# Kernel tuning notes

Measured on AMD Instinct MI355X. Metric: run time of the kernel, lower is better.

Reference implementation:

```python
import math
import jax, jax.numpy as jnp
from jax import lax

D_MODEL = 1024
BATCH = 8
SEQ = 2048
DEPTH = 4

N_MIXERS = 4
N_A = (DEPTH + 3) // 4
N_B = (DEPTH + 2) // 4
N_C = (DEPTH + 1) // 4
N_D = DEPTH // 4
EPS = 1e-6
NEG_INF = -1e30

SSM_WIDTH = D_MODEL
SSM_GROUP = 16
SSM_GROUPS = SSM_WIDTH // SSM_GROUP
SSM_STATE = 64
DT_MIN = 1e-3
DT_MAX = 1e-1

HEAD_DIM = 64
SWA_HEADS = D_MODEL // HEAD_DIM
SWA_KV_HEADS = SWA_HEADS // 8
SWA_WIDTH = SWA_HEADS * HEAD_DIM
WINDOW = 128

REL_BUCKETS = 32
REL_MAX_DIST = 128

MLA_HEADS = 16
MLA_NOPE = 64
MLA_ROPE = 32
MLA_V = 64
MLA_KV_RANK = 256
MLA_Q_RANK = 768
MLA_WIDTH = MLA_HEADS * MLA_V
ROPE_BASE = 10000.0
Q_BLOCK = 128

SGU_WIDTH = D_MODEL
SGU_CHUNK = 128
SGU_GROUPS = 16
SGU_GROUP_DIM = SGU_WIDTH // SGU_GROUPS


def rmsnorm(x, g):
    xf = x.astype(jnp.float32)
    y = xf * lax.rsqrt(jnp.mean(xf * xf, axis=-1, keepdims=True) + EPS)
    return (y * g.astype(jnp.float32)).astype(x.dtype)


def layernorm(x, g, b):
    xf = x.astype(jnp.float32)
    mu = jnp.mean(xf, axis=-1, keepdims=True)
    var = jnp.mean(jnp.square(xf - mu), axis=-1, keepdims=True)
    y = (xf - mu) * lax.rsqrt(var + EPS) * g.astype(jnp.float32) + b.astype(jnp.float32)
    return y.astype(x.dtype)


def _ssm_combine(left, right):
    a1r, a1i, b1r, b1i = left
    a2r, a2i, b2r, b2i = right
    return (a2r * a1r - a2i * a1i,
            a2r * a1i + a2i * a1r,
            a2r * b1r - a2i * b1i + b2r,
            a2r * b1i + a2i * b1r + b2i)


def s5_mixer(u, lam_re, lam_im, log_dt, b_re, b_im, c_re, c_im, d_skip, w_glu, b_glu):
    f32 = jnp.float32
    bsz, L, _ = u.shape
    ug = u.astype(f32).reshape(bsz, L, SSM_GROUPS, SSM_GROUP)
    lr = lam_re.astype(f32)
    li = lam_im.astype(f32)
    dt = jnp.exp(log_dt.astype(f32))[:, None]
    mag = jnp.exp(lr * dt)
    ab_re = mag * jnp.cos(li * dt)
    ab_im = mag * jnp.sin(li * dt)
    den = lr * lr + li * li
    nr = ab_re - 1.0
    f_re = (nr * lr + ab_im * li) / den
    f_im = (ab_im * lr - nr * li) / den
    br = b_re.astype(f32)
    bi = b_im.astype(f32)
    bb_re = f_re[..., None] * br - f_im[..., None] * bi
    bb_im = f_re[..., None] * bi + f_im[..., None] * br
    bu_re = jnp.einsum('blgh,gph->blgp', ug, bb_re)
    bu_im = jnp.einsum('blgh,gph->blgp', ug, bb_im)
    a_re = jnp.broadcast_to(ab_re, (1, L) + ab_re.shape)
    a_im = jnp.broadcast_to(ab_im, (1, L) + ab_im.shape)
    _, _, s_re, s_im = lax.associative_scan(_ssm_combine, (a_re, a_im, bu_re, bu_im), axis=1)
    y = (jnp.einsum('blgp,ghp->blgh', s_re, c_re.astype(f32))
         - jnp.einsum('blgp,ghp->blgh', s_im, c_im.astype(f32)))
    y = y.reshape(bsz, L, SSM_WIDTH) + d_skip.astype(f32) * u.astype(f32)
    y = jax.nn.gelu(y).astype(u.dtype)
    return y * jax.nn.sigmoid(y @ w_glu + b_glu)


def s5_branch(h, w_in, lam_re, lam_im, log_dt, b_re, b_im, c_re, c_im, d_skip, w_glu, b_glu, w_out):
    u, z = jnp.split(h @ w_in, [SSM_WIDTH], axis=-1)
    y = s5_mixer(u, lam_re, lam_im, log_dt, b_re, b_im, c_re, c_im, d_skip, w_glu, b_glu)
    return (y * jax.nn.silu(z)) @ w_out


def t5_bucket(dist):
    max_exact = REL_BUCKETS // 2
    dist_f = jnp.maximum(dist, 1).astype(jnp.float32)
    large = max_exact + (jnp.log(dist_f / max_exact) / math.log(REL_MAX_DIST / max_exact)
                         * (REL_BUCKETS - max_exact)).astype(jnp.int32)
    large = jnp.minimum(large, REL_BUCKETS - 1)
    return jnp.where(dist < max_exact, dist, large)


def sliding_window_attention(q, k, v, sinks, rel_bias):
    bsz, L = q.shape[0], q.shape[1]
    nb = L // WINDOW
    grp = SWA_HEADS // SWA_KV_HEADS
    qb = q.reshape(bsz, nb, WINDOW, SWA_KV_HEADS, grp, HEAD_DIM)

    def band(t):
        prev = jnp.pad(t, ((0, 0), (WINDOW, 0), (0, 0), (0, 0)))[:, :L]
        shp = (bsz, nb, WINDOW, SWA_KV_HEADS, HEAD_DIM)
        return jnp.concatenate([prev.reshape(shp), t.reshape(shp)], axis=2)

    kb = band(k)
    vb = band(v)
    s = jnp.einsum('bnqhgd,bnkhd->bnhgqk', qb, kb).astype(jnp.float32) * (HEAD_DIM ** -0.5)
    qi = jnp.arange(WINDOW)[:, None]
    kj = jnp.arange(2 * WINDOW)[None, :]
    dist = qi + WINDOW - kj
    blk = jnp.arange(nb)[:, None, None]
    valid = (dist >= 0) & (dist < WINDOW) & (blk * WINDOW + kj - WINDOW >= 0)
    bias = rel_bias[t5_bucket(jnp.maximum(dist, 0))]
    bias = jnp.transpose(bias, (2, 0, 1)).reshape(SWA_KV_HEADS, grp, WINDOW, 2 * WINDOW).astype(jnp.float32)
    s = jnp.where(valid[None, :, None, None], s + bias, NEG_INF)
    sink = jnp.broadcast_to(sinks.astype(jnp.float32).reshape(SWA_KV_HEADS, grp, 1, 1), s.shape[:-1] + (1,))
    p = jax.nn.softmax(jnp.concatenate([s, sink], axis=-1), axis=-1)[..., :-1]
    o = jnp.einsum('bnhgqk,bnkhd->bnqhgd', p.astype(v.dtype), vb)
    return o.reshape(bsz, L, SWA_WIDTH)


def swa_branch(h, w_in, sinks, w_out, rel_bias):
    bsz, L, _ = h.shape
    kv_w = SWA_KV_HEADS * HEAD_DIM
    q, k, v, z = jnp.split(h @ w_in, [SWA_WIDTH, SWA_WIDTH + kv_w, SWA_WIDTH + 2 * kv_w], axis=-1)
    q = q.reshape(bsz, L, SWA_HEADS, HEAD_DIM)
    k = k.reshape(bsz, L, SWA_KV_HEADS, HEAD_DIM)
    v = v.reshape(bsz, L, SWA_KV_HEADS, HEAD_DIM)
    o = sliding_window_attention(q, k, v, sinks, rel_bias)
    return (o * jax.nn.silu(z)) @ w_out


def rope_tables(L):
    inv = ROPE_BASE ** (-jnp.arange(0, MLA_ROPE, 2, dtype=jnp.float32) / MLA_ROPE)
    ang = jnp.arange(L, dtype=jnp.float32)[:, None] * inv[None, :]
    return jnp.cos(ang), jnp.sin(ang)


def apply_rope(x, cos, sin):
    xf = x.astype(jnp.float32)
    x1, x2 = jnp.split(xf, 2, axis=-1)
    return jnp.concatenate([x1 * cos - x2 * sin, x2 * cos + x1 * sin], axis=-1).astype(x.dtype)


def causal_block_attention(q, k, v):
    bsz, L, H, dk = q.shape
    nb = L // Q_BLOCK
    scale = dk ** -0.5
    qb = q.reshape(bsz, nb, Q_BLOCK, H, dk).transpose(1, 0, 2, 3, 4)
    kpos = jnp.arange(L)

    def one_block(args):
        qi, n = args
        s = jnp.einsum('bqhd,bkhd->bhqk', qi, k).astype(jnp.float32) * scale
        qpos = n * Q_BLOCK + jnp.arange(Q_BLOCK)
        s = jnp.where(kpos[None, :] <= qpos[:, None], s, NEG_INF)
        p = jax.nn.softmax(s, axis=-1).astype(v.dtype)
        return jnp.einsum('bhqk,bkhd->bqhd', p, v)

    o = lax.map(one_block, (qb, jnp.arange(nb)))
    return o.transpose(1, 0, 2, 3, 4).reshape(bsz, L, H, v.shape[-1])


def mla_branch(h, w_in, q_norm, kv_norm, w_uq, w_ukv, w_out):
    bsz, L, _ = h.shape
    c_q, c_kv, k_rope, z = jnp.split(
        h @ w_in, [MLA_Q_RANK, MLA_Q_RANK + MLA_KV_RANK, MLA_Q_RANK + MLA_KV_RANK + MLA_ROPE], axis=-1)
    q = (rmsnorm(c_q, q_norm) @ w_uq).reshape(bsz, L, MLA_HEADS, MLA_NOPE + MLA_ROPE)
    kv = (rmsnorm(c_kv, kv_norm) @ w_ukv).reshape(bsz, L, MLA_HEADS, MLA_NOPE + MLA_V)
    cos, sin = rope_tables(L)
    q = jnp.concatenate([q[..., :MLA_NOPE], apply_rope(q[..., MLA_NOPE:], cos[:, None], sin[:, None])], axis=-1)
    k_rope = apply_rope(k_rope, cos, sin)
    k = jnp.concatenate([kv[..., :MLA_NOPE],
                         jnp.broadcast_to(k_rope[:, :, None, :], (bsz, L, MLA_HEADS, MLA_ROPE))], axis=-1)
    o = causal_block_attention(q, k, kv[..., MLA_NOPE:])
    return (o.reshape(bsz, L, MLA_WIDTH) * jax.nn.silu(z)) @ w_out


def sgu_branch(h, w_in, ln_g, ln_b, w_s, b_s, w_out):
    bsz, L, _ = h.shape
    uv, z = jnp.split(h @ w_in, [2 * SGU_WIDTH], axis=-1)
    u, v = jnp.split(jax.nn.gelu(uv), 2, axis=-1)
    v = layernorm(v, ln_g, ln_b).reshape(bsz, L // SGU_CHUNK, SGU_CHUNK, SGU_GROUPS, SGU_GROUP_DIM)
    tril = jnp.tril(jnp.ones((SGU_CHUNK, SGU_CHUNK), dtype=bool))
    w = jnp.where(tril[None], w_s, 0.0)
    s = jnp.einsum('gts,bnsgc->bntgc', w, v) + b_s.T[:, :, None]
    s = s.reshape(bsz, L, SGU_WIDTH)
    return (u * s * jax.nn.silu(z)) @ w_out


def setup_inputs(seed: int = 0) -> dict:
    key = jax.random.key(seed)
    ks = iter(jax.random.split(key, 40))
    f32 = jnp.float32

    def nrm(shape, scale):
        return jax.random.normal(next(ks), shape, f32) * scale

    x = nrm((BATCH, SEQ, D_MODEL), 1.0)
    pre_norm = 1.0 + nrm((DEPTH, D_MODEL), 0.05)
    post_norm = 1.0 + nrm((DEPTH, D_MODEL), 0.05)
    rel_bias = nrm((REL_BUCKETS, SWA_HEADS), 0.5)
    a_w_in = nrm((N_A, D_MODEL, 2 * SSM_WIDTH), D_MODEL ** -0.5)
    n_idx = jnp.arange(SSM_STATE, dtype=f32)
    a_lam_re = -0.5 + nrm((N_A, SSM_GROUPS, SSM_STATE), 0.01)
    a_lam_im = jnp.pi * n_idx + nrm((N_A, SSM_GROUPS, SSM_STATE), 0.01)
    a_log_dt = jax.random.uniform(next(ks), (N_A, SSM_GROUPS), f32, math.log(DT_MIN), math.log(DT_MAX))
    a_b_re = nrm((N_A, SSM_GROUPS, SSM_STATE, SSM_GROUP), (2 * SSM_GROUP) ** -0.5)
    a_b_im = nrm((N_A, SSM_GROUPS, SSM_STATE, SSM_GROUP), (2 * SSM_GROUP) ** -0.5)
    a_c_re = nrm((N_A, SSM_GROUPS, SSM_GROUP, SSM_STATE), SSM_STATE ** -0.5)
    a_c_im = nrm((N_A, SSM_GROUPS, SSM_GROUP, SSM_STATE), SSM_STATE ** -0.5)
    a_d = nrm((N_A, SSM_WIDTH), 1.0)
    a_w_glu = nrm((N_A, SSM_WIDTH, SSM_WIDTH), SSM_WIDTH ** -0.5)
    a_b_glu = nrm((N_A, SSM_WIDTH), 0.02)
    a_w_out = nrm((N_A, SSM_WIDTH, D_MODEL), SSM_WIDTH ** -0.5)
    b_w_in = nrm((N_B, D_MODEL, 2 * SWA_WIDTH + 2 * SWA_KV_HEADS * HEAD_DIM), D_MODEL ** -0.5)
    b_sinks = nrm((N_B, SWA_HEADS), 1.0)
    b_w_out = nrm((N_B, SWA_WIDTH, D_MODEL), SWA_WIDTH ** -0.5)
    c_w_in = nrm((N_C, D_MODEL, MLA_Q_RANK + MLA_KV_RANK + MLA_ROPE + MLA_WIDTH), D_MODEL ** -0.5)
# ... rest of the reference not shown
```

## Files before the change

kernel.hip:

```cpp
#include <hip/hip_runtime.h>
#include <cstdio>
#include <cstdint>

#define LAS __attribute__((address_space(3)))
#define GAS __attribute__((address_space(1)))
typedef unsigned short bf16;
typedef short bf16x8 __attribute__((ext_vector_type(8)));
typedef short bf16x4 __attribute__((ext_vector_type(4)));
typedef float f32x4 __attribute__((ext_vector_type(4)));
typedef float f32x2 __attribute__((ext_vector_type(2)));
typedef float f32x16 __attribute__((ext_vector_type(16)));
typedef unsigned u32x4 __attribute__((ext_vector_type(4)));
typedef unsigned u32x2 __attribute__((ext_vector_type(2)));

#ifndef MK_ONE_LAUNCH
#define MK_ONE_LAUNCH 1
#endif

constexpr int BATCH = 8, SEQ = 2048, DM = 1024, MTOK = BATCH * SEQ;
constexpr float EPS = 1e-6f;
constexpr float LOG2E = 1.4426950408889634f;
constexpr int NWAVES = 8, NTHREADS = 512;

__device__ __forceinline__ unsigned cvt_pk_bf16(float lo, float hi) { unsigned r; asm volatile("v_cvt_pk_bf16_f32 %0, %1, %2" : "=v"(r) : "v"(lo), "v"(hi)); return r; }
// ... 432 lines not shown
                for (int n = 0; n < 2; ++n) {
                    const int rl = ai * 128 + wr * 64 + m * 16 + fr, c = wc * 32 + n * 16 + 4 * fq;
                    const f32x4 v = sel ? acc[ai][1][m][n] : acc[ai][0][m][n];
                    *(LAS f32x4*)(T + rl * 128 + c) = v;
                }
        __syncthreads();
        const int tid = wid * 64 + lane;
        if (tid < 256) {
            const int bl = tid >> 6, p = tid & 63;
            const float are = a32[(g * 64 + p) * 2], aim = a32[(g * 64 + p) * 2 + 1];
            float sre = 0.f, sim = 0.f;
            bf16* dst = A2 + ((size_t)(g * 512 + (rm * 4 + bl) * 64)) * 640 + 512 + p;
            const LAS float* src = T + (bl * 64) * 128 + p;
            for (int c = 0; c < 64; ++c) {
                dst[(size_t)c * 640] = f2bf(sre); dst[(size_t)c * 640 + 64] = f2bf(sim);
                const float xre = src[c * 128], xim = src[c * 128 + 64];
                const float nre = are * sre - aim * sim + xre, nim = are * sim + aim * sre + xim;
                sre = nre; sim = nim;
            }
        }
        __syncthreads();
    }
};
struct OrderS5a { int vcu, G; __device__ bool next(int i, pg8::Unit& u) const { const int L = i * G + vcu; if (L >= 128) return false; const int g = L >> 1; u.pm = 2 * g + (L & 1); u.pn = g >> 1; return true; } };
struct OrderS5b { int vcu, G; __device__ bool next(int i, pg8::Unit& u) const { const int L = i * G + vcu; if (L >= 256) return false; const int g = L >> 2; u.pm = 2 * g + ((L >> 1) & 1); u.pn = 2 * g + (L & 1); return true; } };

struct TItem { const float* W; const float* gain; bf16* WT; int ldw, K, src_col0, dst_row0, kb; };
__device__ __forceinline__ void titem_load(const TItem& t, int lane, f32x4 (&w)[8], float (&gv)[8]) {
    const int k0 = 64 * t.kb, c4 = (lane & 7) * 4, kr = lane >> 3;
#pragma unroll
    for (int i = 0; i < 8; ++i) { w[i] = *(const f32x4*)(t.W + (size_t)(k0 + kr + 8 * i) * t.ldw + t.src_col0 + c4); gv[i] = t.gain ? t.gain[k0 + kr + 8 * i] : 1.f; }
}
__device__ __forceinline__ void titem_store(const TItem& t, int lane, const f32x4 (&w)[8], const float (&gv)[8], LAS float* scr) {
    const int k0 = 64 * t.kb, c4 = (lane & 7) * 4, kr = lane >> 3;
#pragma unroll
    for (int i = 0; i < 8; ++i) { LAS float* d = scr + (kr + 8 * i) * 33 + c4; d[0] = w[i].x * gv[i]; d[1] = w[i].y * gv[i]; d[2] = w[i].z * gv[i]; d[3] = w[i].w * gv[i]; }
    asm volatile("s_waitcnt lgkmcnt(0)" ::: "memory");
    const int c = lane & 7;
#pragma unroll
    for (int j = 0; j < 4; ++j) { const int n = (lane >> 3) + 8 * j; const LAS float* s = scr + (8 * c) * 33 + n;
        u32x4 o; o.x = cvt_pk_bf16(s[0 * 33], s[1 * 33]); o.y = cvt_pk_bf16(s[2 * 33], s[3 * 33]); o.z = cvt_pk_bf16(s[4 * 33], s[5 * 33]); o.w = cvt_pk_bf16(s[6 * 33], s[7 * 33]);
        *(u32x4*)(t.WT + (size_t)(t.dst_row0 + n) * t.K + k0 + 8 * c) = o; }
    asm volatile("s_waitcnt lgkmcnt(0)" ::: "memory");
}
__device__ __forceinline__ void rms_rows2_to_bf16(const float* xa, const float* xb, bf16* oa, bf16* ob, int lane) {
    const f32x4* xr0 = (const f32x4*)xa + lane; const f32x4* xr1 = (const f32x4*)xb + lane;
// ... 8 lines not shown
    for (int j = 0; j < 4; ++j) { u32x2 q; q.x = cvt_pk_bf16(v[j].x * r, v[j].y * r); q.y = cvt_pk_bf16(v[j].z * r, v[j].w * r); o8[64 * j] = q;
        u32x2 q2; q2.x = cvt_pk_bf16(w[j].x * r2, w[j].y * r2); q2.y = cvt_pk_bf16(w[j].z * r2, w[j].w * r2); p8[64 * j] = q2; }
}

constexpr int NI0 = 16 * 64, NI1 = 16 * 32, NI3 = 16 * 72, NI5 = 16 * 64, NI6 = 16, NI7 = 12 * 48, NI8 = 4 * 64, NI10 = 16 * 96;
constexpr int NITEMS = NI0 + NI1 * 2 + NI3 + NI1 + NI5 + NI6 + NI7 + NI8 + NI1 + NI10 + NI1;
__device__ __forceinline__ TItem titem_decode(const __attribute__((address_space(4))) Args& a, unsigned char* ws, int r) {
    TItem t;
#define TI(W_, LDW_, K_, SC_, G_, WT_, DR_, KB_) do { t.W = (W_); t.ldw = (LDW_); t.K = (K_); t.src_col0 = (SC_); t.gain = (G_); t.WT = (bf16*)(ws + (WT_)); t.dst_row0 = (DR_); t.kb = (KB_); return t; } while (0)
    if (r < NI0) { const int nb = 64, kb = r / nb, n0 = (r % nb) * 32; TI(a.in[4], 2048, 1024, n0, a.in[1], W_A_IN, n0, kb); } r -= NI0;
    if (r < NI1) { const int nb = 32, kb = r / nb, n0 = (r % nb) * 32; TI(a.in[13], 1024, 1024, n0, nullptr, W_A_GLU, n0, kb); } r -= NI1;
    if (r < NI1) { const int nb = 32, kb = r / nb, n0 = (r % nb) * 32; TI(a.in[15], 1024, 1024, n0, nullptr, W_A_OUT, n0, kb); } r -= NI1;
    if (r < NI3) { const int nb = 72, kb = r / nb, n0 = (r % nb) * 32; TI(a.in[16], 2304, 1024, n0, a.in[1] + 1024, W_B_IN, n0, kb); } r -= NI3;
    if (r < NI1) { const int nb = 32, kb = r / nb, n0 = (r % nb) * 32; TI(a.in[18], 1024, 1024, n0, nullptr, W_B_OUT, n0, kb); } r -= NI1;
    if (r < NI5) { const int nb = 64, kb = r / nb, n0 = (r % nb) * 32; TI(a.in[19], 2080, 1024, n0 < 1024 ? n0 : n0 + 32, a.in[1] + 2048, W_C_IN, n0, kb); } r -= NI5;
    if (r < NI6) { TI(a.in[19], 2080, 1024, 1024, a.in[1] + 2048, W_C_ROPE, 0, r); } r -= NI6;
    if (r < NI7) { const int nb = 48, kb = r / nb, n0 = (r % nb) * 32; TI(a.in[22], 1536, 768, n0, a.in[20], W_C_UQ, n0, kb); } r -= NI7;
    if (r < NI8) { const int nb = 64, kb = r / nb, n0 = (r % nb) * 32; const int sc = n0 < 1024 ? (n0 >> 6) * 128 + (n0 & 63) : ((n0 - 1024) >> 6) * 128 + 64 + (n0 & 63); TI(a.in[23], 2048, 256, sc, a.in[21], W_C_UKV, n0, kb); } r -= NI8;
    if (r < NI1) { const int nb = 32, kb = r / nb, n0 = (r % nb) * 32; TI(a.in[24], 1024, 1024, n0, nullptr, W_C_OUT, n0, kb); } r -= NI1;
    if (r < NI10) { const int nb = 96, kb = r / nb, n0 = (r % nb) * 32; TI(a.in[25], 3072, 1024, n0, a.in[1] + 3072, W_D_IN, n0, kb); } r -= NI10;
    { const int nb = 32, kb = r / nb, n0 = (r % nb) * 32; TI(a.in[30], 1024, 1024, n0, nullptr, W_D_OUT, n0, kb); }
#undef TI
}
__device__ __forceinline__ void prologue(const __attribute__((address_space(4))) Args* ap_, const Ctx& C) {
    const __attribute__((address_space(4))) Args& a = *ap_;
    unsigned char* ws = a.ws;
    LAS float* scr = (LAS float*)(C.lds + C.wave * 16384);
    const int gw = C.vcu * NWAVES + C.wave, NGW = C.G * NWAVES;
    for (int it = gw; it < NITEMS; it += 2 * NGW) {
        const TItem t0 = titem_decode(a, ws, it);
        const bool two = (it + NGW) < NITEMS;
        const TItem t1 = titem_decode(a, ws, two ? it + NGW : it);
        f32x4 w0[8], w1[8]; float g0[8], g1[8];
        titem_load(t0, C.lane, w0, g0); titem_load(t1, C.lane, w1, g1);
        titem_store(t0, C.lane, w0, g0, scr);
        if (two) titem_store(t1, C.lane, w1, g1, scr);
    }
}
__device__ __forceinline__ void prologue_tables(const __attribute__((address_space(4))) Args* ap_, const Ctx& C) {
    const __attribute__((address_space(4))) Args& a = *ap_;
    unsigned char* ws = a.ws;
    const int gw = C.vcu * NWAVES + C.wave, NGW = C.G * NWAVES;
    for (int m = gw; m < MTOK; m += 2 * NGW) { const int m2 = (m + NGW < MTOK) ? m + NGW : m;
        rms_rows2_to_bf16(a.in[0] + (size_t)m * 1024, a.in[0] + (size_t)m2 * 1024, (bf16*)(ws + WS_XN) + (size_t)m * 1024, (bf16*)(ws + WS_XN) + (size_t)m2 * 1024, C.lane); }
    {
        const int gt = C.vcu * NTHREADS + C.tid, NGT = C.G * NTHREADS;
        float* rc = (float*)(ws + TAB_ROPE); float* rsn = rc + 2048 * 16;
        for (int i = gt; i < 2048 * 16; i += NGT) {
            const int pos = i >> 4, j = i & 15;
            const float inv = exp2f(-(float)(2 * j) * (13.287712379549449f / 32.f));
            const float ang = (float)pos * inv;
            rc[i] = cosf(ang); rsn[i] = sinf(ang);
        }
        float* bt = (float*)(ws + TAB_BIAS);
// ... 239 lines not shown
            f32x16 o0 = {0.f,0.f,0.f,0.f,0.f,0.f,0.f,0.f,0.f,0.f,0.f,0.f,0.f,0.f,0.f,0.f}, o1 = o0;
#pragma unroll
            for (int t = 0; t < 5; ++t)
#pragma unroll
                for (int s = 0; s < 2; ++s) {
                    const bf16x8 pf = pack_p(st[t], s);
                    const bf16x8 v0 = ld_vt(Vs + r * SW_VP + 32 * t + 16 * s + 4 * hi), v1 = ld_vt(Vs + (32 + r) * SW_VP + 32 * t + 16 * s + 4 * hi);
                    o0 = MFMA32(v0, pf, o0); o1 = MFMA32(v1, pf, o1);
                }
            const float inv = fast_rcp(l);
#pragma unroll
            for (int i4 = 0; i4 < 4; ++i4) {
                const u32x2 z0 = zg[i4], z1 = zg[4 + i4];
                u32x2 w0, w1;
                w0.x = cvt_pk_bf16(o0[4 * i4 + 0] * inv * bf_lo(z0.x), o0[4 * i4 + 1] * inv * bf_hi(z0.x)); w0.y = cvt_pk_bf16(o0[4 * i4 + 2] * inv * bf_lo(z0.y), o0[4 * i4 + 3] * inv * bf_hi(z0.y));
                w1.x = cvt_pk_bf16(o1[4 * i4 + 0] * inv * bf_lo(z1.x), o1[4 * i4 + 1] * inv * bf_hi(z1.x)); w1.y = cvt_pk_bf16(o1[4 * i4 + 2] * inv * bf_lo(z1.y), o1[4 * i4 + 3] * inv * bf_hi(z1.y));
                st8(GT + ob + 8 * i4, w0); st8(GT + ob + 32 + 8 * i4, w1);
            }
        }
    }
    __syncthreads();
}

constexpr int ML_KP = 104, ML_VP = 72;
__device__ __forceinline__ void mla_phase(const Ctx& C, const bf16* Q, const bf16* KN, const bf16* KR, const bf16* V, const bf16* Z, const float* ssq, const float* rcos, const float* rsin, bf16* GT) {
    LAS bf16* Kb = (LAS bf16*)C.lds;
    LAS bf16* Vb = Kb + 2 * 64 * ML_KP;
    const int r = C.lane & 31, hi = C.lane >> 5;
    const int skey = C.tid >> 3, sch = C.tid & 7;
    const int rkey = (C.tid >> 2) & 63, rch = C.tid & 3;
    for (int ui = 0; ui < 4; ++ui) {
        for (int base = C.vcu; base < 256; base += C.G) {
        const int bh = base >> 1, b = bh >> 4, hh = bh & 15;
        int qb;
        if ((base & 1) == 0) qb = (ui == 0) ? 7 : (ui == 1) ? 0 : (ui == 2) ? 6 : 1; else qb = (ui == 0) ? 5 : (ui == 1) ? 2 : (ui == 2) ? 4 : 3;
        const int q0w = qb * 256 + C.wave * 32;
        const int ntiles = 4 * (qb + 1);
        bf16x8 qf[6];
        { const int qrow = b * 2048 + q0w + r;
          const bf16* qp = Q + (size_t)qrow * 1536 + hh * 96 + 8 * hi;
          u32x4 qraw[6];
#pragma unroll
          for (int s = 0; s < 6; ++s) qraw[s] = ld16(qp + 16 * s);
          float ss = 0.f;
#pragma unroll
          for (int t = 0; t < 12; ++t) ss += ssq[(size_t)(hi * 12 + t) * MTOK + qrow];
          ss += __shfl_xor(ss, 32);
          const float qs = rsqrtf(ss * (1.f / 768.f) + EPS) * QS_MLA;
          const float* cp = rcos + (q0w + r) * 16 + 8 * hi; const float* sp = rsin + (q0w + r) * 16 + 8 * hi;
          const f32x4 c0 = *(const f32x4*)cp, c1 = *(const f32x4*)(cp + 4), s0v = *(const f32x4*)sp, s1v = *(const f32x4*)(sp + 4);
          float f4[8], f5[8]; unpack8(qraw[4], f4); unpack8(qraw[5], f5);
#pragma unroll
          for (int j = 0; j < 8; ++j) { const float cc = j < 4 ? c0[j] : c1[j - 4], sn = j < 4 ? s0v[j] : s1v[j - 4]; const float x1 = f4[j], x2 = f5[j]; f4[j] = (x1 * cc - x2 * sn) * qs; f5[j] = (x2 * cc + x1 * sn) * qs; }
#pragma unroll
          for (int s = 0; s < 4; ++s) { float f[8]; unpack8(qraw[s], f);
#pragma unroll
              for (int j = 0; j < 8; ++j) f[j] *= qs;
              qf[s] = __builtin_bit_cast(bf16x8, pack8(f)); }
          qf[4] = __builtin_bit_cast(bf16x8, pack8(f4)); qf[5] = __builtin_bit_cast(bf16x8, pack8(f5)); }
        float mrun = -1e30f, lrun = 0.f;
        f32x16 o0 = {0.f,0.f,0.f,0.f,0.f,0.f,0.f,0.f,0.f,0.f,0.f,0.f,0.f,0.f,0.f,0.f}, o1 = o0;
        const bf16* knp = KN + (size_t)(b * 2048 + skey) * 1024 + hh * 64 + sch * 8;
        const bf16* vp  = V  + (size_t)(b * 2048 + skey) * 1024 + hh * 64 + sch * 8;
        const bf16* krp = KR + (size_t)(b * 2048 + rkey) * 32 + rch * 8;
        u32x4 gk = ld16(knp), gv = ld16(vp), gr = {0u, 0u, 0u, 0u};
        if (C.tid < 256) gr = ld16(krp);
        for (int t = 0; t < ntiles; ++t) {
            const int bb = t & 1;
            LAS bf16* Kl = Kb + bb * 64 * ML_KP; LAS bf16* Vl = Vb + bb * 64 * ML_VP;
            *(LAS u32x4*)(Kl + skey * ML_KP + sch * 8) = gk;
            if (C.tid < 256) *(LAS u32x4*)(Kl + rkey * ML_KP + 64 + rch * 8) = gr;
            { LAS bf16* vd = Vl + (sch * 8) * ML_VP + skey;
              vd[0 * ML_VP] = (bf16)(gv.x & 0xffff); vd[1 * ML_VP] = (bf16)(gv.x >> 16); vd[2 * ML_VP] = (bf16)(gv.y & 0xffff); vd[3 * ML_VP] = (bf16)(gv.y >> 16);
              vd[4 * ML_VP] = (bf16)(gv.z & 0xffff); vd[5 * ML_VP] = (bf16)(gv.z >> 16); vd[6 * ML_VP] = (bf16)(gv.w & 0xffff); vd[7 * ML_VP] = (bf16)(gv.w >> 16); }
            __syncthreads();
            if (t + 1 < ntiles) { const size_t adv = (size_t)(t + 1) * 64; gk = ld16(knp + adv * 1024); gv = ld16(vp + adv * 1024); if (C.tid < 256) gr = ld16(krp + adv * 32); }
            const int k0 = t * 64;
            if (k0 <= q0w + 31) {
                f32x16 s0 = {0.f,0.f,0.f,0.f,0.f,0.f,0.f,0.f,0.f,0.f,0.f,0.f,0.f,0.f,0.f,0.f}, s1 = s0;
#pragma unroll
                for (int s = 0; s < 6; ++s) {
                    const bf16x8 k0f = *(const LAS bf16x8*)(Kl + r * ML_KP + 16 * s + 8 * hi), k1f = *(const LAS bf16x8*)(Kl + (32 + r) * ML_KP + 16 * s + 8 * hi);
                    s0 = MFMA32(k0f, qf[s], s0); s1 = MFMA32(k1f, qf[s], s1);
                }
                if (k0 + 63 > q0w) {
                    const int qpos = q0w + r;
#pragma unroll
                    for (int i = 0; i < 16; ++i) { const int kp = k0 + crow(i, hi); if (kp > qpos) s0[i] = -1e30f; if (kp + 32 > qpos) s1[i] = -1e30f; }
                }
                float tm = s0[0];
#pragma unroll
                for (int i = 1; i < 16; ++i) tm = fmaxf(tm, s0[i]);
#pragma unroll
                for (int i = 0; i < 16; ++i) tm = fmaxf(tm, s1[i]);
                tm = fmaxf(tm, __shfl_xor(tm, 32));
                const float mn = fmaxf(mrun, tm), alpha = fast_exp2(mrun - mn);
                mrun = mn;
                float ps = 0.f;
#pragma unroll
                for (int i = 0; i < 16; ++i) { s0[i] = fast_exp2(s0[i] - mn); s1[i] = fast_exp2(s1[i] - mn); ps += s0[i] + s1[i]; }
                lrun = lrun * alpha + ps;
#pragma unroll
                for (int i = 0; i < 16; ++i) { o0[i] *= alpha; o1[i] *= alpha; }
#pragma unroll
                for (int s = 0; s < 2; ++s) {
                    const bf16x8 p0 = pack_p(s0, s), p1 = pack_p(s1, s);
                    const bf16x8 va0 = ld_vt(Vl + r * ML_VP + 16 * s + 4 * hi), va1 = ld_vt(Vl + (32 + r) * ML_VP + 16 * s + 4 * hi);
                    const bf16x8 vb0 = ld_vt(Vl + r * ML_VP + 32 + 16 * s + 4 * hi), vb1 = ld_vt(Vl + (32 + r) * ML_VP + 32 + 16 * s + 4 * hi);
                    o0 = MFMA32(va0, p0, o0); o1 = MFMA32(va1, p0, o1);
                    o0 = MFMA32(vb0, p1, o0); o1 = MFMA32(vb1, p1, o1);
                }
            }
        }
        const float lt = lrun + __shfl_xor(lrun, 32);
        const float inv = fast_rcp(lt);
        const size_t ob = (size_t)(b * 2048 + q0w + r) * 1024 + hh * 64 + 4 * hi;
#pragma unroll
        for (int i4 = 0; i4 < 4; ++i4) {
            const u32x2 z0 = *(const u32x2*)(Z + ob + 8 * i4), z1 = *(const u32x2*)(Z + ob + 32 + 8 * i4);
            u32x2 w0, w1;
            w0.x = cvt_pk_bf16(o0[4 * i4 + 0] * inv * bf_lo(z0.x), o0[4 * i4 + 1] * inv * bf_hi(z0.x)); w0.y = cvt_pk_bf16(o0[4 * i4 + 2] * inv * bf_lo(z0.y), o0[4 * i4 + 3] * inv * bf_hi(z0.y));
            w1.x = cvt_pk_bf16(o1[4 * i4 + 0] * inv * bf_lo(z1.x), o1[4 * i4 + 1] * inv * bf_hi(z1.x)); w1.y = cvt_pk_bf16(o1[4 * i4 + 2] * inv * bf_lo(z1.y), o1[4 * i4 + 3] * inv * bf_hi(z1.y));
            st8(GT + ob + 8 * i4, w0); st8(GT + ob + 32 + 8 * i4, w1);
        }
        }
    }
    __syncthreads();
}

constexpr int SG_WP = 136, SG_NP = 136;
__device__ __forceinline__ void sgu_phase(const Ctx& C, const bf16* U, const bf16* Vv, const bf16* Z, const float* ssum, const float* ssq, const float* lng, const float* lnb,
                                          const bf16* wsb, const float* bs_, bf16* GT) {
    LAS bf16* Wl = (LAS bf16*)C.lds;
    LAS bf16* Vn = Wl + 128 * SG_WP;
    LAS float* St = (LAS float*)(Vn + 64 * SG_NP);
    LAS float* Pp = St + 256;
    const int r = C.lane & 31, hi = C.lane >> 5;
    const int ct = C.wave & 1, tt = C.wave >> 1;
    for (int item = C.vcu; item < 256; item += C.G) {
        const int bn = item >> 1, gh = item & 1, b = bn >> 4, n = bn & 15;
        const int tok0 = b * 2048 + n * 128;
        __syncthreads();
// ... 76 lines not shown
#define PH_MASK 0xFFFFFFu
#endif
#ifndef REP_MASK
#define REP_MASK 0u
#endif
#define RUNS(k) ((((REP_MASK) >> (k)) & 1u) ? 2 : 1)
__global__ void __launch_bounds__(NTHREADS, 2) hybrid_fwd(Args args) {
    extern __shared__ __attribute__((aligned(16))) unsigned char lds_raw[];
    Ctx C;
    C.lds = (LAS unsigned char*)lds_raw;
    C.tid = threadIdx.x; C.lane = C.tid & 63; C.wave = __builtin_amdgcn_readfirstlane(C.tid >> 6);
    C.G = gridDim.x; { const int bx = blockIdx.x; C.vcu = (C.G % 8 == 0) ? (bx % 8) * (C.G / 8) + bx / 8 : bx; }
    volatile LAS unsigned* MISC = (volatile LAS unsigned*)(C.lds + LDSCTL_OFF);
    for (int u = C.tid; u < (LDS_BYTES - LDSCTL_OFF) / 4; u += NTHREADS) ((LAS unsigned*)(C.lds + LDSCTL_OFF))[u] = 0u;
    __syncthreads();
    const int lo = args.ph_lo, hi = args.ph_hi;
    if (hi - lo > 1) (void)xcd_barrier_post((unsigned*)(args.ws + WS_CTL) + CW_BAR, MISC + 8);
#define IN(k) (((PH_MASK >> (k)) & 1u) && lo <= (k) && (k) < hi)
#define SEAM(k) do { if (IN(k) && IN((k) + 1)) { XcdBarrier b_; b_.bar = (unsigned*)(((const AS4 Args*)__builtin_amdgcn_kernarg_segment_ptr())->ws + WS_CTL) + CW_BAR; b_.x = xb_xcc_id(); \
        b_.st = (volatile LAS unsigned*)(C.lds + LDSCTL_OFF) + 8; xcd_barrier(b_); } } while (0)
    LAS unsigned char* ring = C.lds;
    const int bx = (int)blockIdx.x;

    if (IN(0)) for (int rep_ = 0; rep_ < RUNS(0); ++rep_) { { PH_BEGIN; prologue(ap, C); } { PH_BEGIN; prologue_tables(ap, C); } { PH_BEGIN; prologue_s5(ap, C); } } SEAM(0);

    if (IN(1)) for (int rep_ = 0; rep_ < RUNS(1); ++rep_) { PH_BEGIN; pg8::Gemm g{P_XN, (const bf16*)(ws + W_A_IN), 1024, 1024, 1024}; pg8::StaticOrder S; S.init(MTOK, 2048, C.G, bx);
        Epi8<OpAin> E{{(bf16*)(ws + S5_A2), P_ZB}}; pg8::gemm_phase<Epi8<OpAin>, pg8::StaticOrder, true>(ring, g, S, E); } SEAM(1);
    if (IN(2)) for (int rep_ = 0; rep_ < RUNS(2); ++rep_) { PH_BEGIN; pg8::Gemm g{(const bf16*)(ws + S5_A2), (const bf16*)(ws + S5_BST), 512, 640, 512}; OrderS5a S{C.vcu, C.G};
        EpiAscan E{(const float*)(ws + TAB_A32), (bf16*)(ws + S5_A2)}; pg8::gemm_phase<EpiAscan, OrderS5a, false>(ring, g, S, E); } SEAM(2);
    if (IN(3)) for (int rep_ = 0; rep_ < RUNS(3); ++rep_) { PH_BEGIN; pg8::Gemm g{(const bf16*)(ws + S5_A2), (const bf16*)(ws + S5_B2), 640, 640, 640}; OrderS5b S{C.vcu, C.G};
        Epi8<OpAy> E{{(const bf16*)(ws + S5_A2), ap->in[12], P_YB}}; pg8::gemm_phase<Epi8<OpAy>, OrderS5b, false>(ring, g, S, E); } SEAM(3);
    if (IN(4)) for (int rep_ = 0; rep_ < RUNS(4); ++rep_) { PH_BEGIN; pg8::Gemm g{P_YB, (const bf16*)(ws + W_A_GLU), 1024, 1024, 1024}; pg8::StaticOrder S; S.init(MTOK, 1024, C.G, bx);
        Epi8<OpAglu> E{{P_YB, P_ZB, ap->in[14], P_GT}}; pg8::gemm_phase<Epi8<OpAglu>, pg8::StaticOrder, false>(ring, g, S, E); } SEAM(4);
    if (IN(5)) for (int rep_ = 0; rep_ < RUNS(5); ++rep_) { PH_BEGIN; pg8::Gemm g{P_GT, (const bf16*)(ws + W_A_OUT), 1024, 1024, 1024}; pg8::StaticOrder S; S.init(MTOK, 1024, C.G, bx);
        Epi8<OpOut> E{{P_YB}}; pg8::gemm_phase<Epi8<OpOut>, pg8::StaticOrder, false>(ring, g, S, E); } SEAM(5);
    if (IN(6)) for (int rep_ = 0; rep_ < RUNS(6); ++rep_) { PH_BEGIN; row_phase(C, P_YB, ap->in[0], ap->out, ap->in[2], P_XN, true); } SEAM(6);

    if (IN(7)) for (int rep_ = 0; rep_ < RUNS(7); ++rep_) { PH_BEGIN; pg8::Gemm g{P_XN, (const bf16*)(ws + W_B_IN), 1024, 1024, 1024}; pg8::StaticOrder S; S.init(MTOK, 2304, C.G, bx);
        Epi8<OpBin> E{{(bf16*)(ws + SW_Q), (bf16*)(ws + SW_KV), P_ZB}}; pg8::gemm_phase<Epi8<OpBin>, pg8::StaticOrder, true>(ring, g, S, E); } SEAM(7);
    if (IN(8)) for (int rep_ = 0; rep_ < RUNS(8); ++rep_) { PH_BEGIN; swa_phase(C, (const bf16*)(ws + SW_Q), (const bf16*)(ws + SW_KV), P_ZB, (const float*)(ws + TAB_BIAS), ap->in[17], P_GT); } SEAM(8);
    if (IN(9)) for (int rep_ = 0; rep_ < RUNS(9); ++rep_) { PH_BEGIN; pg8::Gemm g{P_GT, (const bf16*)(ws + W_B_OUT), 1024, 1024, 1024}; pg8::StaticOrder S; S.init(MTOK, 1024, C.G, bx);
        Epi8<OpOut> E{{P_YB}}; pg8::gemm_phase<Epi8<OpOut>, pg8::StaticOrder, false>(ring, g, S, E); } SEAM(9);
    if (IN(10)) for (int rep_ = 0; rep_ < RUNS(10); ++rep_) { PH_BEGIN; row_phase(C, P_YB, ap->out, ap->out, ap->in[2] + 1024, P_XN, true); } SEAM(10);

    if (IN(11)) for (int rep_ = 0; rep_ < RUNS(11); ++rep_) { PH_BEGIN; pg8::Gemm g{P_XN, (const bf16*)(ws + W_C_IN), 1024, 1024, 1024}; pg8::StaticOrder S; S.init(MTOK, 2048, C.G, bx);
        Epi8<OpCin> E{{(bf16*)(ws + ML_CQ), (bf16*)(ws + ML_CKV), P_ZB, P_S1}}; pg8::gemm_phase<Epi8<OpCin>, pg8::StaticOrder, true>(ring, g, S, E);
        krope_phase(C, P_XN, (const bf16*)(ws + W_C_ROPE), P_RCOS, P_RSIN, (bf16*)(ws + ML_KR)); } SEAM(11);
    if (IN(12)) for (int rep_ = 0; rep_ < RUNS(12); ++rep_) { PH_BEGIN;
        { pg8::Gemm g{(const bf16*)(ws + ML_CQ), (const bf16*)(ws + W_C_UQ), 768, 768, 768}; pg8::StaticOrder S; S.init(MTOK, 1536, C.G, bx);
          Epi8<OpQ> E{{(bf16*)(ws + ML_Q)}}; pg8::gemm_phase<Epi8<OpQ>, pg8::StaticOrder, true>(ring, g, S, E); }
        { pg8::Gemm g{(const bf16*)(ws + ML_CKV), (const bf16*)(ws + W_C_UKV), 256, 256, 256}; pg8::StaticOrder S; S.init(MTOK, 2048, C.G, C.G - 1 - bx);
          EpiCukv E{P_S1, (bf16*)(ws + ML_KN), (bf16*)(ws + ML_V)}; pg8::gemm_phase<EpiCukv, pg8::StaticOrder, true>(ring, g, S, E); }
    } SEAM(12);
    if (IN(13)) for (int rep_ = 0; rep_ < RUNS(13); ++rep_) { PH_BEGIN; mla_phase(C, (const bf16*)(ws + ML_Q), (const bf16*)(ws + ML_KN), (const bf16*)(ws + ML_KR), (const bf16*)(ws + ML_V), P_ZB, P_S1, P_RCOS, P_RSIN, P_GT); } SEAM(13);
    if (IN(14)) for (int rep_ = 0; rep_ < RUNS(14); ++rep_) { PH_BEGIN; pg8::Gemm g{P_GT, (const bf16*)(ws + W_C_OUT), 1024, 1024, 1024}; pg8::StaticOrder S; S.init(MTOK, 1024, C.G, bx);
        Epi8<OpOut> E{{P_YB}}; pg8::gemm_phase<Epi8<OpOut>, pg8::StaticOrder, false>(ring, g, S, E); } SEAM(14);
    if (IN(15)) for (int rep_ = 0; rep_ < RUNS(15); ++rep_) { PH_BEGIN; row_phase(C, P_YB, ap->out, ap->out, ap->in[2] + 2048, P_XN, true); } SEAM(15);

    if (IN(16)) for (int rep_ = 0; rep_ < RUNS(16); ++rep_) { PH_BEGIN; pg8::Gemm g{P_XN, (const bf16*)(ws + W_D_IN), 1024, 1024, 1024}; pg8::StaticOrder S; S.init(MTOK, 3072, C.G, bx);
        Epi8<OpDin> E{{(bf16*)(ws + SG_U), (bf16*)(ws + SG_V), P_ZB, P_S1, P_S2}}; pg8::gemm_phase<Epi8<OpDin>, pg8::StaticOrder, true>(ring, g, S, E); } SEAM(16);
    if (IN(17)) for (int rep_ = 0; rep_ < RUNS(17); ++rep_) { PH_BEGIN; sgu_phase(C, (const bf16*)(ws + SG_U), (const bf16*)(ws + SG_V), P_ZB, P_S1, P_S2, ap->in[26], ap->in[27], (const bf16*)(ws + TAB_WS), ap->in[29], P_GT); } SEAM(17);
    if (IN(18)) for (int rep_ = 0; rep_ < RUNS(18); ++rep_) { PH_BEGIN; pg8::Gemm g{P_GT, (const bf16*)(ws + W_D_OUT), 1024, 1024, 1024}; pg8::StaticOrder S; S.init(MTOK, 1024, C.G, bx);
        Epi8<OpOut> E{{P_YB}}; pg8::gemm_phase<Epi8<OpOut>, pg8::StaticOrder, false>(ring, g, S, E); } SEAM(18);
    if (IN(19)) for (int rep_ = 0; rep_ < RUNS(19); ++rep_) { PH_BEGIN; row_phase(C, P_YB, ap->out, ap->out, ap->in[2] + 3072, P_XN, false); }
#undef IN
#undef SEAM
}

extern "C" void kernel_launch(void* const* d_in, const int* in_sizes, int n_in, void* d_out, int out_size, void* d_ws, size_t ws_size, hipStream_t stream) {
    static int grid = 0;
    if (grid == 0) {
        if (n_in != 31 || out_size != MTOK * DM || ws_size < WS_END) { fprintf(stderr, "kernel_launch: unexpected shapes (n_in %d, out %d, ws %zu)\n", n_in, out_size, ws_size); grid = -1; return; }
        int dev = 0, cus = 0, per_cu = 0;
        if (hipGetDevice(&dev) != hipSuccess || hipDeviceGetAttribute(&cus, hipDeviceAttributeMultiprocessorCount, dev) != hipSuccess) { grid = -1; return; }
        if (hipFuncSetAttribute((const void*)hybrid_fwd, hipFuncAttributeMaxDynamicSharedMemorySize, LDS_BYTES) != hipSuccess) { fprintf(stderr, "kernel_launch: hipFuncSetAttribute failed\n"); grid = -1; return; }
// ... 18 lines not shown
```

Measured before the change: 1.164 ms.

## Widen MLA key steps to 128, defer weight transposes, rebalance UKV GEMM order

```diff
diff --git a/kernel.hip b/kernel.hip
--- a/kernel.hip
+++ b/kernel.hip
@@ -478,6 +478,8 @@
         __syncthreads();
     }
 };
+struct OrderUkv { int bx; __device__ bool next(int i, pg8::Unit& u) const { int L; if (bx >= 128) { if (i >= 3) return false; L = (bx - 128) * 3 + i; } else { if (i >= 1) return false; L = 384 + bx; }
+    u.pm = L >> 3; u.pn = L & 7; return true; } };
 struct OrderS5a { int vcu, G; __device__ bool next(int i, pg8::Unit& u) const { const int L = i * G + vcu; if (L >= 128) return false; const int g = L >> 1; u.pm = 2 * g + (L & 1); u.pn = g >> 1; return true; } };
 struct OrderS5b { int vcu, G; __device__ bool next(int i, pg8::Unit& u) const { const int L = i * G + vcu; if (L >= 256) return false; const int g = L >> 2; u.pm = 2 * g + ((L >> 1) & 1); u.pn = 2 * g + (L & 1); return true; } };
 
@@ -532,14 +534,15 @@
     { const int nb = 32, kb = r / nb, n0 = (r % nb) * 32; TI(a.in[30], 1024, 1024, n0, nullptr, W_D_OUT, n0, kb); }
 #undef TI
 }
-__device__ __forceinline__ void prologue(const __attribute__((address_space(4))) Args* ap_, const Ctx& C) {
+__device__ __forceinline__ void prologue(const __attribute__((address_space(4))) Args* ap_, const Ctx& C, int it_lo, int it_hi, int cu_lo) {
     const __attribute__((address_space(4))) Args& a = *ap_;
     unsigned char* ws = a.ws;
+    if (C.vcu < cu_lo) return;
     LAS float* scr = (LAS float*)(C.lds + C.wave * 16384);
-    const int gw = C.vcu * NWAVES + C.wave, NGW = C.G * NWAVES;
-    for (int it = gw; it < NITEMS; it += 2 * NGW) {
+    const int gw = (C.vcu - cu_lo) * NWAVES + C.wave, NGW = (C.G - cu_lo) * NWAVES;
+    for (int it = it_lo + gw; it < it_hi; it += 2 * NGW) {
         const TItem t0 = titem_decode(a, ws, it);
-        const bool two = (it + NGW) < NITEMS;
+        const bool two = (it + NGW) < it_hi;
         const TItem t1 = titem_decode(a, ws, two ? it + NGW : it);
         f32x4 w0[8], w1[8]; float g0[8], g1[8];
         titem_load(t0, C.lane, w0, g0); titem_load(t1, C.lane, w1, g1);
@@ -825,20 +828,25 @@
     __syncthreads();
 }
 
-constexpr int ML_KP = 104, ML_VP = 72;
+constexpr int ML_KP = 104, ML_VP = 136;
 __device__ __forceinline__ void mla_phase(const Ctx& C, const bf16* Q, const bf16* KN, const bf16* KR, const bf16* V, const bf16* Z, const float* ssq, const float* rcos, const float* rsin, bf16* GT) {
     LAS bf16* Kb = (LAS bf16*)C.lds;
-    LAS bf16* Vb = Kb + 2 * 64 * ML_KP;
+    LAS bf16* Vb = Kb + 2 * 128 * ML_KP;
     const int r = C.lane & 31, hi = C.lane >> 5;
     const int skey = C.tid >> 3, sch = C.tid & 7;
-    const int rkey = (C.tid >> 2) & 63, rch = C.tid & 3;
+    const int rkey = C.tid >> 2, rch = C.tid & 3;
+    int vo[2][4];
+#pragma unroll
+    for (int dt = 0; dt < 2; ++dt) { const int d = r + 32 * dt, swz = ((d >> 3) & 7) << 2;
+#pragma unroll
+        for (int e = 0; e < 4; ++e) vo[dt][e] = d * ML_VP + (((e >> 1) * 16 + 4 * hi + (e & 1) * 8) ^ swz); }
     for (int ui = 0; ui < 4; ++ui) {
         for (int base = C.vcu; base < 256; base += C.G) {
         const int bh = base >> 1, b = bh >> 4, hh = bh & 15;
         int qb;
         if ((base & 1) == 0) qb = (ui == 0) ? 7 : (ui == 1) ? 0 : (ui == 2) ? 6 : 1; else qb = (ui == 0) ? 5 : (ui == 1) ? 2 : (ui == 2) ? 4 : 3;
         const int q0w = qb * 256 + C.wave * 32;
-        const int ntiles = 4 * (qb + 1);
+        const int nsteps = 2 * (qb + 1);
         bf16x8 qf[6];
         { const int qrow = b * 2048 + q0w + r;
           const bf16* qp = Q + (size_t)qrow * 1536 + hh * 96 + 8 * hi;
@@ -861,66 +869,86 @@
               for (int j = 0; j < 8; ++j) f[j] *= qs;
               qf[s] = __builtin_bit_cast(bf16x8, pack8(f)); }
           qf[4] = __builtin_bit_cast(bf16x8, pack8(f4)); qf[5] = __builtin_bit_cast(bf16x8, pack8(f5)); }
+        const size_t ob = (size_t)(b * 2048 + q0w + r) * 1024 + hh * 64 + 4 * hi;
+        u32x2 zg[8];
+#pragma unroll
+        for (int i4 = 0; i4 < 4; ++i4) { zg[i4] = *(const u32x2*)(Z + ob + 8 * i4); zg[4 + i4] = *(const u32x2*)(Z + ob + 32 + 8 * i4); }
         float mrun = -1e30f, lrun = 0.f;
         f32x16 o0 = {0.f,0.f,0.f,0.f,0.f,0.f,0.f,0.f,0.f,0.f,0.f,0.f,0.f,0.f,0.f,0.f}, o1 = o0;
         const bf16* knp = KN + (size_t)(b * 2048 + skey) * 1024 + hh * 64 + sch * 8;
         const bf16* vp  = V  + (size_t)(b * 2048 + skey) * 1024 + hh * 64 + sch * 8;
         const bf16* krp = KR + (size_t)(b * 2048 + rkey) * 32 + rch * 8;
-        u32x4 gk = ld16(knp), gv = ld16(vp), gr = {0u, 0u, 0u, 0u};
-        if (C.tid < 256) gr = ld16(krp);
-        for (int t = 0; t < ntiles; ++t) {
+        u32x4 gk0 = ld16(knp), gk1 = ld16(knp + 64 * 1024), gv0 = ld16(vp), gv1 = ld16(vp + 64 * 1024), gr = ld16(krp);
+        for (int t = 0; t < nsteps; ++t) {
             const int bb = t & 1;
-            LAS bf16* Kl = Kb + bb * 64 * ML_KP; LAS bf16* Vl = Vb + bb * 64 * ML_VP;
-            *(LAS u32x4*)(Kl + skey * ML_KP + sch * 8) = gk;
-            if (C.tid < 256) *(LAS u32x4*)(Kl + rkey * ML_KP + 64 + rch * 8) = gr;
-            { LAS bf16* vd = Vl + (sch * 8) * ML_VP + skey;
-              vd[0 * ML_VP] = (bf16)(gv.x & 0xffff); vd[1 * ML_VP] = (bf16)(gv.x >> 16); vd[2 * ML_VP] = (bf16)(gv.y & 0xffff); vd[3 * ML_VP] = (bf16)(gv.y >> 16);
-              vd[4 * ML_VP] = (bf16)(gv.z & 0xffff); vd[5 * ML_VP] = (bf16)(gv.z >> 16); vd[6 * ML_VP] = (bf16)(gv.w & 0xffff); vd[7 * ML_VP] = (bf16)(gv.w >> 16); }
+            LAS bf16* Kl = Kb + bb * 128 * ML_KP; LAS bf16* Vl = Vb + bb * 64 * ML_VP;
+            *(LAS u32x4*)(Kl + skey * ML_KP + sch * 8) = gk0; *(LAS u32x4*)(Kl + (64 + skey) * ML_KP + sch * 8) = gk1;
+            *(LAS u32x4*)(Kl + rkey * ML_KP + 64 + rch * 8) = gr;
+            { LAS bf16* vd = Vl + (sch * 8) * ML_VP + (skey ^ (sch << 2));
+              vd[0 * ML_VP] = (bf16)(gv0.x & 0xffff); vd[1 * ML_VP] = (bf16)(gv0.x >> 16); vd[2 * ML_VP] = (bf16)(gv0.y & 0xffff); vd[3 * ML_VP] = (bf16)(gv0.y >> 16);
+              vd[4 * ML_VP] = (bf16)(gv0.z & 0xffff); vd[5 * ML_VP] = (bf16)(gv0.z >> 16); vd[6 * ML_VP] = (bf16)(gv0.w & 0xffff); vd[7 * ML_VP] = (bf16)(gv0.w >> 16);
+              vd += 64;
+              vd[0 * ML_VP] = (bf16)(gv1.x & 0xffff); vd[1 * ML_VP] = (bf16)(gv1.x >> 16); vd[2 * ML_VP] = (bf16)(gv1.y & 0xffff); vd[3 * ML_VP] = (bf16)(gv1.y >> 16);
+              vd[4 * ML_VP] = (bf16)(gv1.z & 0xffff); vd[5 * ML_VP] = (bf16)(gv1.z >> 16); vd[6 * ML_VP] = (bf16)(gv1.w & 0xffff); vd[7 * ML_VP] = (bf16)(gv1.w >> 16); }
             __syncthreads();
-            if (t + 1 < ntiles) { const size_t adv = (size_t)(t + 1) * 64; gk = ld16(knp + adv * 1024); gv = ld16(vp + adv * 1024); if (C.tid < 256) gr = ld16(krp + adv * 32); }
-            const int k0 = t * 64;
+            if (t + 1 < nsteps) { const size_t adv = (size_t)(t + 1) * 128; gk0 = ld16(knp + adv * 1024); gk1 = ld16(knp + (adv + 64) * 1024); gv0 = ld16(vp + adv * 1024); gv1 = ld16(vp + (adv + 64) * 1024); gr = ld16(krp + adv * 32); }
+            const int k0 = t * 128;
             if (k0 <= q0w + 31) {
-                f32x16 s0 = {0.f,0.f,0.f,0.f,0.f,0.f,0.f,0.f,0.f,0.f,0.f,0.f,0.f,0.f,0.f,0.f}, s1 = s0;
-#pragma unroll
-                for (int s = 0; s < 6; ++s) {
-                    const bf16x8 k0f = *(const LAS bf16x8*)(Kl + r * ML_KP + 16 * s + 8 * hi), k1f = *(const LAS bf16x8*)(Kl + (32 + r) * ML_KP + 16 * s + 8 * hi);
-                    s0 = MFMA32(k0f, qf[s], s0); s1 = MFMA32(k1f, qf[s], s1);
+                f32x16 sc[4];
+#pragma unroll
+                for (int kt = 0; kt < 4; ++kt) sc[kt] = (f32x16){0.f,0.f,0.f,0.f,0.f,0.f,0.f,0.f,0.f,0.f,0.f,0.f,0.f,0.f,0.f,0.f};
+                __builtin_amdgcn_s_setprio(1);
+#pragma unroll
+                for (int s = 0; s < 6; ++s)
+#pragma unroll
+                    for (int kt = 0; kt < 4; ++kt) { const bf16x8 kf = *(const LAS bf16x8*)(Kl + (32 * kt + r) * ML_KP + 16 * s + 8 * hi); sc[kt] = MFMA32(kf, qf[s], sc[kt]); }
+                __builtin_amdgcn_s_setprio(0);
+                if (k0 + 127 > q0w) {
+                    const int qpos = q0w + r;
+#pragma unroll
+                    for (int kt = 0; kt < 4; ++kt)
+#pragma unroll
+                        for (int i = 0; i < 16; ++i) { if (k0 + 32 * kt + crow(i, hi) > qpos) sc[kt][i] = -1e30f; }
                 }
-                if (k0 + 63 > q0w) {
-                    const int qpos = q0w + r;
-#pragma unroll
-                    for (int i = 0; i < 16; ++i) { const int kp = k0 + crow(i, hi); if (kp > qpos) s0[i] = -1e30f; if (kp + 32 > qpos) s1[i] = -1e30f; }
+                float tm = sc[0][0];
+#pragma unroll
+                for (int kt = 0; kt < 4; ++kt)
+#pragma unroll
+                    for (int i = 0; i < 16; ++i) tm = fmaxf(tm, sc[kt][i]);
+                tm = fmaxf(tm, __shfl_xor(tm, 32));
+                if (!__all(tm <= mrun)) {
+                    const float mn = fmaxf(mrun, tm), alpha = fast_exp2(mrun - mn);
+                    mrun = mn; lrun *= alpha;
+#pragma unroll
+                    for (int i = 0; i < 16; ++i) { o0[i] *= alpha; o1[i] *= alpha; }
                 }
-                float tm = s0[0];
-#pragma unroll
-                for (int i = 1; i < 16; ++i) tm = fmaxf(tm, s0[i]);
-#pragma unroll
-                for (int i = 0; i < 16; ++i) tm = fmaxf(tm, s1[i]);
-                tm = fmaxf(tm, __shfl_xor(tm, 32));
-                const float mn = fmaxf(mrun, tm), alpha = fast_exp2(mrun - mn);
-                mrun = mn;
                 float ps = 0.f;
 #pragma unroll
-                for (int i = 0; i < 16; ++i) { s0[i] = fast_exp2(s0[i] - mn); s1[i] = fast_exp2(s1[i] - mn); ps += s0[i] + s1[i]; }
-                lrun = lrun * alpha + ps;
-#pragma unroll
-                for (int i = 0; i < 16; ++i) { o0[i] *= alpha; o1[i] *= alpha; }
-#pragma unroll
-                for (int s = 0; s < 2; ++s) {
-                    const bf16x8 p0 = pack_p(s0, s), p1 = pack_p(s1, s);
-                    const bf16x8 va0 = ld_vt(Vl + r * ML_VP + 16 * s + 4 * hi), va1 = ld_vt(Vl + (32 + r) * ML_VP + 16 * s + 4 * hi);
-                    const bf16x8 vb0 = ld_vt(Vl + r * ML_VP + 32 + 16 * s + 4 * hi), vb1 = ld_vt(Vl + (32 + r) * ML_VP + 32 + 16 * s + 4 * hi);
-                    o0 = MFMA32(va0, p0, o0); o1 = MFMA32(va1, p0, o1);
-                    o0 = MFMA32(vb0, p1, o0); o1 = MFMA32(vb1, p1, o1);
-                }
+                for (int kt = 0; kt < 4; ++kt)
+#pragma unroll
+                    for (int i = 0; i < 16; ++i) { const float p = fast_exp2(sc[kt][i] - mrun); sc[kt][i] = p; ps += p; }
+                lrun += ps;
+                __builtin_amdgcn_s_setprio(1);
+#pragma unroll
+                for (int kt = 0; kt < 4; ++kt)
+#pragma unroll
+                    for (int s = 0; s < 2; ++s) {
+                        const bf16x8 pf = pack_p(sc[kt], s);
+                        const LAS bf16* vb = Vl + 32 * kt;
+                        const u32x2 a0 = *(const LAS u32x2*)(vb + vo[0][2 * s]), a1 = *(const LAS u32x2*)(vb + vo[0][2 * s + 1]);
+                        const u32x2 b0 = *(const LAS u32x2*)(vb + vo[1][2 * s]), b1 = *(const LAS u32x2*)(vb + vo[1][2 * s + 1]);
+                        u32x4 va; va.x = a0.x; va.y = a0.y; va.z = a1.x; va.w = a1.y;
+                        u32x4 vb4; vb4.x = b0.x; vb4.y = b0.y; vb4.z = b1.x; vb4.w = b1.y;
+                        o0 = MFMA32(__builtin_bit_cast(bf16x8, va), pf, o0); o1 = MFMA32(__builtin_bit_cast(bf16x8, vb4), pf, o1);
+                    }
+                __builtin_amdgcn_s_setprio(0);
             }
         }
         const float lt = lrun + __shfl_xor(lrun, 32);
         const float inv = fast_rcp(lt);
-        const size_t ob = (size_t)(b * 2048 + q0w + r) * 1024 + hh * 64 + 4 * hi;
 #pragma unroll
         for (int i4 = 0; i4 < 4; ++i4) {
-            const u32x2 z0 = *(const u32x2*)(Z + ob + 8 * i4), z1 = *(const u32x2*)(Z + ob + 32 + 8 * i4);
+            const u32x2 z0 = zg[i4], z1 = zg[4 + i4];
             u32x2 w0, w1;
             w0.x = cvt_pk_bf16(o0[4 * i4 + 0] * inv * bf_lo(z0.x), o0[4 * i4 + 1] * inv * bf_hi(z0.x)); w0.y = cvt_pk_bf16(o0[4 * i4 + 2] * inv * bf_lo(z0.y), o0[4 * i4 + 3] * inv * bf_hi(z0.y));
             w1.x = cvt_pk_bf16(o1[4 * i4 + 0] * inv * bf_lo(z1.x), o1[4 * i4 + 1] * inv * bf_hi(z1.x)); w1.y = cvt_pk_bf16(o1[4 * i4 + 2] * inv * bf_lo(z1.y), o1[4 * i4 + 3] * inv * bf_hi(z1.y));
@@ -1043,12 +1071,13 @@
     LAS unsigned char* ring = C.lds;
     const int bx = (int)blockIdx.x;
 
-    if (IN(0)) for (int rep_ = 0; rep_ < RUNS(0); ++rep_) { { PH_BEGIN; prologue(ap, C); } { PH_BEGIN; prologue_tables(ap, C); } { PH_BEGIN; prologue_s5(ap, C); } } SEAM(0);
+    if (IN(0)) for (int rep_ = 0; rep_ < RUNS(0); ++rep_) { { PH_BEGIN; prologue(ap, C, 0, NI0 + 2 * NI1, 0); } { PH_BEGIN; prologue_tables(ap, C); } { PH_BEGIN; prologue_s5(ap, C); } } SEAM(0);
 
     if (IN(1)) for (int rep_ = 0; rep_ < RUNS(1); ++rep_) { PH_BEGIN; pg8::Gemm g{P_XN, (const bf16*)(ws + W_A_IN), 1024, 1024, 1024}; pg8::StaticOrder S; S.init(MTOK, 2048, C.G, bx);
         Epi8<OpAin> E{{(bf16*)(ws + S5_A2), P_ZB}}; pg8::gemm_phase<Epi8<OpAin>, pg8::StaticOrder, true>(ring, g, S, E); } SEAM(1);
     if (IN(2)) for (int rep_ = 0; rep_ < RUNS(2); ++rep_) { PH_BEGIN; pg8::Gemm g{(const bf16*)(ws + S5_A2), (const bf16*)(ws + S5_BST), 512, 640, 512}; OrderS5a S{C.vcu, C.G};
-        EpiAscan E{(const float*)(ws + TAB_A32), (bf16*)(ws + S5_A2)}; pg8::gemm_phase<EpiAscan, OrderS5a, false>(ring, g, S, E); } SEAM(2);
+        EpiAscan E{(const float*)(ws + TAB_A32), (bf16*)(ws + S5_A2)}; pg8::gemm_phase<EpiAscan, OrderS5a, false>(ring, g, S, E);
+        prologue(ap, C, NI0 + 2 * NI1, NITEMS, (C.G >= 256) ? 128 : 0); } SEAM(2);
     if (IN(3)) for (int rep_ = 0; rep_ < RUNS(3); ++rep_) { PH_BEGIN; pg8::Gemm g{(const bf16*)(ws + S5_A2), (const bf16*)(ws + S5_B2), 640, 640, 640}; OrderS5b S{C.vcu, C.G};
         Epi8<OpAy> E{{(const bf16*)(ws + S5_A2), ap->in[12], P_YB}}; pg8::gemm_phase<Epi8<OpAy>, OrderS5b, false>(ring, g, S, E); } SEAM(3);
     if (IN(4)) for (int rep_ = 0; rep_ < RUNS(4); ++rep_) { PH_BEGIN; pg8::Gemm g{P_YB, (const bf16*)(ws + W_A_GLU), 1024, 1024, 1024}; pg8::StaticOrder S; S.init(MTOK, 1024, C.G, bx);
@@ -1070,8 +1099,10 @@
     if (IN(12)) for (int rep_ = 0; rep_ < RUNS(12); ++rep_) { PH_BEGIN;
         { pg8::Gemm g{(const bf16*)(ws + ML_CQ), (const bf16*)(ws + W_C_UQ), 768, 768, 768}; pg8::StaticOrder S; S.init(MTOK, 1536, C.G, bx);
           Epi8<OpQ> E{{(bf16*)(ws + ML_Q)}}; pg8::gemm_phase<Epi8<OpQ>, pg8::StaticOrder, true>(ring, g, S, E); }
-        { pg8::Gemm g{(const bf16*)(ws + ML_CKV), (const bf16*)(ws + W_C_UKV), 256, 256, 256}; pg8::StaticOrder S; S.init(MTOK, 2048, C.G, C.G - 1 - bx);
-          EpiCukv E{P_S1, (bf16*)(ws + ML_KN), (bf16*)(ws + ML_V)}; pg8::gemm_phase<EpiCukv, pg8::StaticOrder, true>(ring, g, S, E); }
+        { pg8::Gemm g{(const bf16*)(ws + ML_CKV), (const bf16*)(ws + W_C_UKV), 256, 256, 256};
+          EpiCukv E{P_S1, (bf16*)(ws + ML_KN), (bf16*)(ws + ML_V)};
+          if (C.G == 256) { OrderUkv S{bx}; pg8::gemm_phase<EpiCukv, OrderUkv, true>(ring, g, S, E); }
+          else { pg8::StaticOrder S; S.init(MTOK, 2048, C.G, C.G - 1 - bx); pg8::gemm_phase<EpiCukv, pg8::StaticOrder, true>(ring, g, S, E); } }
     } SEAM(12);
     if (IN(13)) for (int rep_ = 0; rep_ < RUNS(13); ++rep_) { PH_BEGIN; mla_phase(C, (const bf16*)(ws + ML_Q), (const bf16*)(ws + ML_KN), (const bf16*)(ws + ML_KR), (const bf16*)(ws + ML_V), P_ZB, P_S1, P_RCOS, P_RSIN, P_GT); } SEAM(13);
     if (IN(14)) for (int rep_ = 0; rep_ < RUNS(14); ++rep_) { PH_BEGIN; pg8::Gemm g{P_GT, (const bf16*)(ws + W_C_OUT), 1024, 1024, 1024}; pg8::StaticOrder S; S.init(MTOK, 1024, C.G, bx);
```

Result: faster. 1.115 ms (-4.2%).
